# Kernel tuning notes

Hardware: AMD Instinct MI355X
Metric: run time of the kernel (lower is better)

The kernel has to match this reference:

```python
"""One layer of a hybrid diffusion / flow-matching backbone (parallel head groups: FNet-style Fourier mixing + differential attention, then a ConvGLU channel mixer), run for two request groups with shared weights.

Inputs:
  x_prompt (BATCH, SEQ, D_MODEL)            context tokens of new requests (modulated by c_ctx)
  x_sample (DEC_BATCH, DEC_SEQ, D_MODEL)    noisy latent grid tokens (row = t // GRID_W, col = t % GRID_W)
  cache_k  (DEC_BATCH, DEPTH, N_DIFF_HEADS, PAST_LEN, 2, DIFF_HEAD_DIM)  cached QK-normed context keys (k1|k2)
  cache_v  (DEC_BATCH, DEPTH, N_DIFF_HEADS, PAST_LEN, DIFF_V_DIM)       cached context values
  c (DEC_BATCH, D_MODEL) conditioning, c_ctx (D_MODEL,) learned context modulation vector, then weights.
Outputs (tuple):
  y_prompt (BATCH, SEQ, D_MODEL)
  y_sample (DEC_BATCH, DEC_SEQ, D_MODEL)
  new_k    (BATCH, DEPTH, N_DIFF_HEADS, SEQ, 2, DIFF_HEAD_DIM)
  new_v    (BATCH, DEPTH, N_DIFF_HEADS, SEQ, DIFF_V_DIM)
"""
import math
import jax, jax.numpy as jnp
from jax import lax

D_MODEL = 1024
BATCH = 16
SEQ = 256
DEPTH = 1
DEC_BATCH = 8
DEC_SEQ = 1024
PAST_LEN = 512

GRID_W = 64
N_DIFF_HEADS = 6
DIFF_HEAD_DIM = 64
DIFF_V_DIM = 2 * DIFF_HEAD_DIM
N_FOURIER_HEADS = 4
FOURIER_HEAD_DIM = 64
D_FOURIER = N_FOURIER_HEADS * FOURIER_HEAD_DIM
D_ATTN = N_DIFF_HEADS * DIFF_V_DIM
D_MIX = D_FOURIER + D_ATTN
D_QK = N_DIFF_HEADS * 2 * DIFF_HEAD_DIM
D_IN = D_FOURIER + 2 * D_QK + D_ATTN
D_FF = 2816
CONV_W = 3
ROPE_THETA = 10000.0
EPS = 1e-6
Q_BLOCK = 128


def rmsnorm(x, g):
    xf = x.astype(jnp.float32)
    y = xf * lax.rsqrt(jnp.mean(xf * xf, axis=-1, keepdims=True) + EPS)
    return (y * g.astype(jnp.float32)).astype(x.dtype)


def ada_modulation(cond, w_ada, b_ada):
    m = jax.nn.silu(cond) @ w_ada + b_ada
    return jnp.split(m[:, None, :], 6, axis=-1)


def axial_rope_tables(n_tokens):
    rows = n_tokens // GRID_W
    row = jnp.repeat(jnp.arange(rows, dtype=jnp.float32), GRID_W)
    col = jnp.tile(jnp.arange(GRID_W, dtype=jnp.float32), rows)
    n_freq = DIFF_HEAD_DIM // 4
    inv = ROPE_THETA ** (-jnp.arange(n_freq, dtype=jnp.float32) / n_freq)
    ang_r = (row[:, None] * inv)[:, None, :]
    ang_c = (col[:, None] * inv)[:, None, :]
    return (jnp.cos(ang_r), jnp.sin(ang_r), jnp.cos(ang_c), jnp.sin(ang_c))


def rope_half(x, cos, sin):
    x1, x2 = jnp.split(x, 2, axis=-1)
    cos = cos.astype(x.dtype)
    sin = sin.astype(x.dtype)
    return jnp.concatenate([x1 * cos - x2 * sin, x2 * cos + x1 * sin], axis=-1)


def apply_axial_rope(x, cos_r, sin_r, cos_c, sin_c):
    xr, xc = jnp.split(x, 2, axis=-1)
    return jnp.concatenate([rope_half(xr, cos_r, sin_r), rope_half(xc, cos_c, sin_c)], axis=-1)


def fourier_mix(xf):
    B, S, _ = xf.shape
    z = xf.reshape(B, S, N_FOURIER_HEADS, FOURIER_HEAD_DIM).astype(jnp.float32)
    y = jnp.fft.fftn(z, axes=(1, 3), norm='ortho').real
    return y.reshape(B, S, D_FOURIER).astype(xf.dtype)


def diff_attention(q, k, v, lam):
    B, H, Sq = q.shape[:3]
    nb = Sq // Q_BLOCK
    qb = q.reshape(B, H, nb, Q_BLOCK, 2, DIFF_HEAD_DIM).transpose(2, 0, 1, 3, 4, 5)
    scale = DIFF_HEAD_DIM ** -0.5

    def block(qblk):
        s = jnp.einsum('bhqcd,bhkcd->bhcqk', qblk, k).astype(jnp.float32) * scale
        p = jax.nn.softmax(s, axis=-1)
        a = p[:, :, 0] - lam * p[:, :, 1]
        return jnp.einsum('bhqk,bhkd->bhqd', a.astype(v.dtype), v)

    o = lax.map(block, qb)
    return o.transpose(1, 2, 0, 3, 4).reshape(B, H, Sq, DIFF_V_DIM)


def conv_glu(h, w_gate, w_up, conv_w, conv_b, w_down):
    g = h @ w_gate
    gp = jnp.pad(g, ((0, 0), (1, 1), (0, 0)))
    g = gp[:, :-2] * conv_w[0] + gp[:, 1:-1] * conv_w[1] + gp[:, 2:] * conv_w[2] + conv_b
    return (jax.nn.silu(g) * (h @ w_up)) @ w_down


def trunk_layer(x, cond, lp, layer_idx, rope, k_ctx, v_ctx):
    (n1, n2, w_ada, b_ada, w_in, qg, kg, lq1, lk1, lq2, lk2, subg, w_out,
     w_gate, w_up, conv_w, conv_b, w_down) = lp
    B, S, _ = x.shape
    shift1, scale1, gate1, shift2, scale2, gate2 = ada_modulation(cond, w_ada, b_ada)

    h = rmsnorm(x, n1) * (1 + scale1) + shift1
    proj = h @ w_in
    xf, q, k, v = jnp.split(proj, [D_FOURIER, D_FOURIER + D_QK, D_FOURIER + 2 * D_QK], axis=-1)
    q = rmsnorm(q.reshape(B, S, N_DIFF_HEADS, 2, DIFF_HEAD_DIM), qg).transpose(0, 2, 1, 3, 4)
    k = rmsnorm(k.reshape(B, S, N_DIFF_HEADS, 2, DIFF_HEAD_DIM), kg).transpose(0, 2, 1, 3, 4)
    v = v.reshape(B, S, N_DIFF_HEADS, DIFF_V_DIM).transpose(0, 2, 1, 3)
    if rope is not None:
        q = apply_axial_rope(q, *rope)
        k = apply_axial_rope(k, *rope)
    if k_ctx is not None:
        k_all = jnp.concatenate([k, k_ctx.astype(k.dtype)], axis=2)
        v_all = jnp.concatenate([v, v_ctx.astype(v.dtype)], axis=2)
    else:
        k_all, v_all = k, v
    lam_init = 0.8 - 0.6 * math.exp(-0.3 * layer_idx)
    lam = (jnp.exp(jnp.sum(lq1.astype(jnp.float32) * lk1.astype(jnp.float32)))
           - jnp.exp(jnp.sum(lq2.astype(jnp.float32) * lk2.astype(jnp.float32))) + lam_init)
    o = diff_attention(q, k_all, v_all, lam)
    o = rmsnorm(o, subg) * (1.0 - lam_init)
    o = o.transpose(0, 2, 1, 3).reshape(B, S, D_ATTN)
    mix = jnp.concatenate([fourier_mix(xf), o], axis=-1) @ w_out
    x = x + gate1 * mix

    h2 = rmsnorm(x, n2) * (1 + scale2) + shift2
    x = x + gate2 * conv_glu(h2, w_gate, w_up, conv_w, conv_b, w_down)
    return x, k, v


def setup_inputs(seed: int = 0) -> dict:
    key = jax.random.key(seed)
    ks = jax.random.split(key, 26)
    f32 = jnp.float32

    def nrm(k, shape, s):
        return jax.random.normal(k, shape, f32) * s

    return {
        'x_prompt': nrm(ks[0], (BATCH, SEQ, D_MODEL), 1.0),
        'x_sample': nrm(ks[1], (DEC_BATCH, DEC_SEQ, D_MODEL), 1.0),
        'cache_k': nrm(ks[2], (DEC_BATCH, DEPTH, N_DIFF_HEADS, PAST_LEN, 2, DIFF_HEAD_DIM), 1.0),
        'cache_v': nrm(ks[3], (DEC_BATCH, DEPTH, N_DIFF_HEADS, PAST_LEN, DIFF_V_DIM), 1.0),
        'c': nrm(ks[4], (DEC_BATCH, D_MODEL), 1.0),
        'c_ctx': nrm(ks[5], (D_MODEL,), 1.0),
        'norm1_g': 1.0 + nrm(ks[6], (DEPTH, D_MODEL), 0.02),
        'norm2_g': 1.0 + nrm(ks[7], (DEPTH, D_MODEL), 0.02),
        'w_ada': nrm(ks[8], (DEPTH, D_MODEL, 6 * D_MODEL), 0.5 * D_MODEL ** -0.5),
        'b_ada': nrm(ks[9], (DEPTH, 6 * D_MODEL), 0.02),
        'w_in': nrm(ks[10], (DEPTH, D_MODEL, D_IN), D_MODEL ** -0.5),
        'q_norm_g': 1.0 + nrm(ks[11], (DEPTH, DIFF_HEAD_DIM), 0.02),
        'k_norm_g': 1.0 + nrm(ks[12], (DEPTH, DIFF_HEAD_DIM), 0.02),
        'lam_q1': nrm(ks[13], (DEPTH, DIFF_HEAD_DIM), 0.1),
        'lam_k1': nrm(ks[14], (DEPTH, DIFF_HEAD_DIM), 0.1),
        'lam_q2': nrm(ks[15], (DEPTH, DIFF_HEAD_DIM), 0.1),
        'lam_k2': nrm(ks[16], (DEPTH, DIFF_HEAD_DIM), 0.1),
        'subln_g': 1.0 + nrm(ks[17], (DEPTH, DIFF_V_DIM), 0.02),
        'w_out': nrm(ks[18], (DEPTH, D_MIX, D_MODEL), D_MIX ** -0.5),
        'w_gate': nrm(ks[19], (DEPTH, D_MODEL, D_FF), D_MODEL ** -0.5),
        'w_up': nrm(ks[20], (DEPTH, D_MODEL, D_FF), D_MODEL ** -0.5),
        'conv_w': nrm(ks[21], (DEPTH, CONV_W, D_FF), CONV_W ** -0.5),
        'conv_b': nrm(ks[22], (DEPTH, D_FF), 0.02),
        'w_down': nrm(ks[23], (DEPTH, D_FF, D_MODEL), D_FF ** -0.5),
    }


def reference(x_prompt, x_sample, cache_k, cache_v, c, c_ctx,
              norm1_g, norm2_g, w_ada, b_ada, w_in, q_norm_g, k_norm_g,
              lam_q1, lam_k1, lam_q2, lam_k2, subln_g, w_out,
              w_gate, w_up, conv_w, conv_b, w_down):
    rope = axial_rope_tables(x_sample.shape[1])
    y_p = x_prompt
    y_s = x_sample
    k_list, v_list = [], []
    for i in range(DEPTH):
        lp = (norm1_g[i], norm2_g[i], w_ada[i], b_ada[i], w_in[i], q_norm_g[i], k_norm_g[i],
              lam_q1[i], lam_k1[i], lam_q2[i], lam_k2[i], subln_g[i], w_out[i],
              w_gate[i], w_up[i], conv_w[i], conv_b[i], w_down[i])
        y_p, k_i, v_i = trunk_layer(y_p, c_ctx[None, :], lp, i, None, None, None)
        k_list.append(k_i)
        v_list.append(v_i)
        y_s, _, _ = trunk_layer(y_s, c, lp, i, rope, cache_k[:, i], cache_v[:, i])
    new_k = jnp.stack(k_list, axis=1)
    new_v = jnp.stack(v_list, axis=1)
    return (y_p, y_s, new_k, new_v)
```

## Files before the change

kernel.hip:

```cpp
#include <hip/hip_runtime.h>
#include <cstdio>
#include <cstdint>

#ifndef MK_N_LAUNCHES
#define MK_N_LAUNCHES 1
#endif
#define LAS __attribute__((address_space(3)))
#define GAS __attribute__((address_space(1)))
typedef unsigned short bf16_t;
typedef short bf16x8 __attribute__((ext_vector_type(8)));
typedef short s16x4 __attribute__((ext_vector_type(4)));
typedef float f32x2 __attribute__((ext_vector_type(2)));
typedef float f32x4 __attribute__((ext_vector_type(4)));
typedef float f32x16 __attribute__((ext_vector_type(16)));
typedef unsigned u32x2 __attribute__((ext_vector_type(2)));
typedef unsigned u32x4 __attribute__((ext_vector_type(4)));
typedef __bf16 bf16x2_t __attribute__((ext_vector_type(2)));
typedef GAS unsigned gu32;
#define RLX_AGENT __ATOMIC_RELAXED, __HIP_MEMORY_SCOPE_AGENT
#define LDS_WAIT() asm volatile("s_waitcnt lgkmcnt(0)" ::: "memory")
#define VM_WAIT() asm volatile("s_waitcnt vmcnt(0)" ::: "memory")
__device__ __forceinline__ unsigned pk2(float lo, float hi) { f32x2 v = {lo, hi}; bf16x2_t b = __builtin_convertvector(v, bf16x2_t); return __builtin_bit_cast(unsigned, b); }
__device__ __forceinline__ bf16_t f2bf(float x) { return (bf16_t)(pk2(x, 0.f) & 0xffffu); }
__device__ __forceinline__ float wave_sum(float v) {
#pragma unroll
    for (int o = 1; o < 64; o <<= 1) v += __shfl_xor(v, o);
    return v;
}
__device__ __forceinline__ float wave_max(float v) {
#pragma unroll
    for (int o = 1; o < 64; o <<= 1) v = fmaxf(v, __shfl_xor(v, o));
    return v;
}

constexpr int DM = 1024, NTOK = 12288, NTOK_P = 4096, NH = 6;
constexpr int SP = 256, SS = 1024, SKS = 1536, PAST = 512;
constexpr int DIN = 2560, DFF = 2816, KOUT = 1280, NGU = 5632, NADA = 6144;
constexpr float EPS = 1e-6f;
constexpr float C2 = 0.125f * 1.4426950408889634f;
constexpr float ONE_M_LAMINIT = 0.8f, LAM_INIT = 0.2f;

constexpr size_t MiB = 1u << 20;
constexpr size_t WS_CTL = 0, CTL_ZERO_BYTES = 1 * MiB;
constexpr size_t WS_ADA = 1 * MiB;
constexpr size_t WS_BIAS2 = 1 * MiB + 256 * 1024;
constexpr size_t WS_ROPE = 1 * MiB + 512 * 1024;
constexpr size_t WS_SSQ = 2 * MiB;
constexpr size_t WS_WIN = 3 * MiB;
constexpr size_t WS_WOUT = 8 * MiB;
constexpr size_t WS_WGU = 11 * MiB;
constexpr size_t WS_WDN = 22 * MiB;
constexpr size_t WS_DFTS = 28 * MiB;
constexpr size_t WS_DFTP = 32 * MiB;
constexpr size_t WS_H = 33 * MiB;
constexpr size_t WS_XFT_P = 58 * MiB, WS_XFT_S = 60 * MiB;
constexpr size_t WS_Q_P = 64 * MiB, WS_Q_S = 70 * MiB;
constexpr size_t WS_K_P = 82 * MiB, WS_K_S = 88 * MiB;
constexpr size_t WS_V_P = 106 * MiB, WS_V_S = 112 * MiB;
constexpr size_t WS_MIX = 130 * MiB;
constexpr size_t WS_G = 58 * MiB, WS_U = 124 * MiB;
constexpr size_t WS_X1 = 190 * MiB;
constexpr size_t WS_END = 238 * MiB;
constexpr int CW_TMO = 0, CW_CODE = 1, CW_KMAX = 64, CW_BAR = 4096;

constexpr int RING_OFF = 0, RING_BYTES = 131072;
constexpr int ATT_WSC_OFF = RING_BYTES;
constexpr int LDSCTL_OFF = RING_BYTES + 2048, MISC_OFF = LDSCTL_OFF + 320;
constexpr int LDS_BYTES = 147456;
constexpr int NWAVES = 8;
namespace pg8 {
#define PG8_LAS __attribute__((address_space(3)))
typedef unsigned short bf16_t;
typedef short bf16x8 __attribute__((ext_vector_type(8)));
typedef float f32x4 __attribute__((ext_vector_type(4)));
typedef unsigned u32x4 __attribute__((ext_vector_type(4)));
constexpr int BM = 256, BK = 64, HALF = 128, HTB = HALF * BK * 2  , STAGE_BYTES = 8 * HTB, NXCD = 8, WGM = 8;

__host__ __device__ __forceinline__ int lds_byte(int r, int c) { const int st = (r >> 4) * 2 + (c >> 5), rr = r & 15, cc = c & 31, ob = rr * 64 + cc * 2; return st * 1024 + (ob ^ (((ob >> 9) & 1) << 5)); }
__host__ __device__ __forceinline__ void stage_rc(int b, int& R, int& C) { const int st = b / 1024, sb = b % 1024, swz = sb ^ (((sb >> 9) & 1) << 5); R = (st >> 1) * 16 + swz / 64; C = (st & 1) * 32 + (swz % 64) / 2; }
__host__ __device__ __forceinline__ int perm32(int rho) { const int n = rho >> 4, i = rho & 15; return 8 * (i >> 2) + 4 * n + (i & 3); }

struct Unit { int pm, pn; };
struct Gemm { const bf16_t* A; const bf16_t* Bt; int M, N, K; };

struct StaticOrder {
    int nM, nN, nwg, G, c;
    __host__ __device__ void init(int M, int N, int G_, int c_) { nM = M / BM; nN = N / BM; nwg = nM * nN; G = G_; c = c_; }
    __host__ __device__ bool next(int i, Unit& u) const {
        const long L = (long)i * G + c; if (L >= nwg) return false;
        int wgid = (int)L; { const int q = nwg / NXCD, r = nwg % NXCD, xcd = wgid % NXCD, off = wgid / NXCD; wgid = (xcd < r ? xcd * (q + 1) : r * (q + 1) + (xcd - r) * q) + off; }
        const int nig = WGM * nN, gid = wgid / nig, fm = gid * WGM, gsz = (nM - fm) < WGM ? (nM - fm) : WGM;
        u.pm = fm + ((wgid % nig) % gsz); u.pn = (wgid % nig) / gsz; return true;
    }
    __device__ __forceinline__ void a_ready(const Unit&) const {}
    __device__ __forceinline__ void done(const Unit&) const {}
};

__device__ __forceinline__ unsigned cvt_pk_bf16(float lo, float hi) { unsigned r; asm volatile("v_cvt_pk_bf16_f32 %0, %1, %2" : "=v"(r) : "v"(lo), "v"(hi)); return r; }
template <class Epi, class Sched, bool ALIGN_EPI = false, bool SP2 = false>
__device__ __forceinline__ void gemm_phase(PG8_LAS unsigned char* lds, const Gemm g, const Sched& S, const Epi& E) {
    const int tid = threadIdx.x, wid = __builtin_amdgcn_readfirstlane(tid >> 6), lane = tid & 63, wr = wid >> 2, wc = wid & 3, fr = lane & 15, fq = lane >> 4;
    const int K = g.K, nt = K / BK;
    unsigned voffA[2], voffB[2];
#pragma unroll
    for (int i = 0; i < 2; ++i) { int R, C; stage_rc(tid * 16 + i * 8192, R, C); const int Rb = Epi::PERM ? ((R & ~31) + perm32(R & 31)) : R;
        voffA[i] = (unsigned)(R * K + C) * 2u; voffB[i] = (unsigned)(Rb * K + C) * 2u; }
    const size_t kstep = (size_t)(BK * 2);
    const size_t hstep = (size_t)HALF * K * 2;
    const size_t tstep = 2 * hstep;
    const unsigned ldsw = (unsigned)wid * 1024u;
    const int aoff = lds_byte(wr * 64 + fr, fq * 8), boff = lds_byte(wc * 32 + fr, fq * 8);
#define PG8_SA(b, h) (((b) * 2 + (h)) * HTB)
#define PG8_SB(b, h) ((4 + (b) * 2 + (h)) * HTB)
#define PG8_STAGE(bufoff, gbase, voff) do { _Pragma("unroll") for (int _i = 0; _i < 2; ++_i) \
        __builtin_amdgcn_global_load_lds((const unsigned*)((const char*)(gbase) + (voff)[_i]), (PG8_LAS unsigned*)(lds + (bufoff) + ldsw + _i * 8192), 16, 0, 0); } while (0)
#define PG8_LDA(dst, b, h) do { _Pragma("unroll") for (int m = 0; m < 4; ++m) _Pragma("unroll") for (int k = 0; k < 2; ++k) dst[m][k] = *(const PG8_LAS bf16x8*)(lds + PG8_SA(b, h) + aoff + m * 2048 + k * 1024); } while (0)
#define PG8_LDB(dst, b, h) do { _Pragma("unroll") for (int n = 0; n < 2; ++n) _Pragma("unroll") for (int k = 0; k < 2; ++k) dst[n][k] = *(const PG8_LAS bf16x8*)(lds + PG8_SB(b, h) + boff + n * 2048 + k * 1024); } while (0)
#define PG8_MMA(ai, bj, At, Bt) do { __builtin_amdgcn_s_setprio(1); _Pragma("unroll") for (int m = 0; m < 4; ++m) _Pragma("unroll") for (int n = 0; n < 2; ++n) _Pragma("unroll") for (int k = 0; k < 2; ++k) \
        acc[ai][bj][m][n] = __builtin_amdgcn_mfma_f32_16x16x32_bf16(Bt[n][k], At[m][k], acc[ai][bj][m][n], 0, 0, 0); __builtin_amdgcn_s_setprio(0); } while (0)
#define PG8_WAIT_V(n) asm volatile("s_waitcnt vmcnt(" #n ")" ::: "memory")
#define PG8_WAIT_L(n) asm volatile("s_waitcnt lgkmcnt(" #n ")" ::: "memory")
#define PG8_BAR __builtin_amdgcn_s_barrier()
#define PG8_SCHED __builtin_amdgcn_sched_barrier(0)
    Unit cur, nxt; int ui = 0;
    if (!S.next(0, cur)) return;
    f32x4 acc[2][2][4][2];
#pragma unroll
    for (int a = 0; a < 2; ++a)
#pragma unroll
        for (int b = 0; b < 2; ++b)
#pragma unroll
            for (int m = 0; m < 4; ++m)
#pragma unroll
                for (int n = 0; n < 2; ++n) acc[a][b][m][n] = (f32x4){0.f, 0.f, 0.f, 0.f};
    bf16x8 At[4][2], B0[2][2], B1[2][2];
    const char* cA = (const char*)g.A + (size_t)cur.pm * tstep; const char* cB = (const char*)g.Bt + (size_t)cur.pn * tstep;
    S.a_ready(cur);
    if constexpr (SP2) {
        PG8_STAGE(PG8_SB(0, 0), cB, voffB); PG8_STAGE(PG8_SB(0, 1), cB + hstep, voffB); PG8_STAGE(PG8_SA(0, 0), cA, voffA); PG8_STAGE(PG8_SA(0, 1), cA + hstep, voffA);
        if (wr == 1) PG8_BAR;
        PG8_WAIT_V(2); PG8_BAR;
        PG8_STAGE(PG8_SB(1, 0), cB + kstep, voffB); PG8_STAGE(PG8_SA(1, 0), cA + kstep, voffA); PG8_STAGE(PG8_SB(1, 1), cB + hstep + kstep, voffB);
        PG8_WAIT_V(6); PG8_BAR;
// ... 518 lines not shown
                    for (int bj = 0; bj < 2; ++bj)
#pragma unroll
                        for (int n = 0; n < 2; ++n) v[bj][n] = v[bj][n] * rinv * g[bj][n];
                    if (!prompt) {
#pragma unroll
                        for (int bj = 0; bj < 2; ++bj) { const f32x4 t0 = rt[bj][0], t1 = rt[bj][1];
                            const float cs[4] = {t0[0], t0[2], t1[0], t1[2]}, sn[4] = {t0[1], t0[3], t1[1], t1[3]};
#pragma unroll
                            for (int e = 0; e < 4; ++e) { const float x1 = v[bj][0][e], x2 = v[bj][1][e]; v[bj][0][e] = x1 * cs[e] - x2 * sn[e]; v[bj][1][e] = x2 * cs[e] + x1 * sn[e]; } }
                    }
                    if (!isq && prompt) { float* nk = newk + ((size_t)((b * NH + head) * SP + s) * 2 + comp) * 64 + 4 * fq;
#pragma unroll
                        for (int bj = 0; bj < 2; ++bj)
#pragma unroll
                            for (int n = 0; n < 2; ++n) *(f32x4*)(nk + 32 * bj + 16 * n) = v[bj][n]; }
                    const float osc = isq ? C2 : 1.0f; bf16_t* drow = dst + (size_t)s * 64 + 4 * fq;
#pragma unroll
                    for (int bj = 0; bj < 2; ++bj)
#pragma unroll
                        for (int n = 0; n < 2; ++n) { const f32x4 x = v[bj][n] * osc; u32x2 w; w.x = pk2(x[0], x[1]); w.y = pk2(x[2], x[3]); *(u32x2*)(drow + 32 * bj + 16 * n) = w; }
                    asm volatile("" ::: "memory");
                }
            }
        } else {
            const int t = u.pn - 7;
#pragma unroll
            for (int bj = 0; bj < 2; ++bj) { const int head = 2 * t + bj;
                bf16_t* dst = (bf16_t*)(ws + (prompt ? WS_V_P : WS_V_S)) + ((size_t)(b * NH + head) * Sk) * 128 + 32 * wc + 8 * fq;
                float* nv = newv + ((size_t)(b * NH + head) * SP) * 128 + 32 * wc + 8 * fq;
#pragma unroll
                for (int ai = 0; ai < 2; ++ai)
#pragma unroll
                    for (int m = 0; m < 4; ++m) { const int s = s0 + 128 * ai + 64 * wr + 16 * m + fr; const f32x4 a = acc[ai][bj][m][0], c = acc[ai][bj][m][1];
                        u32x4 w; w.x = pk2(a[0], a[1]); w.y = pk2(a[2], a[3]); w.z = pk2(c[0], c[1]); w.w = pk2(c[2], c[3]); *(u32x4*)(dst + (size_t)s * 128) = w;
                        if (prompt) { *(f32x4*)(nv + (size_t)s * 128) = a; *(f32x4*)(nv + (size_t)s * 128 + 4) = c; } } }
        }
    }
};
struct EpiFourier {
    static constexpr bool PERM = false, AFTER_DRAIN = false;
    bf16_t* mix; int S, tok0;
    __device__ __forceinline__ void operator()(const f32x4 (&acc)[2][2][4][2], const Unit& u, int wr, int wc, int fr_, int fq_) const {
        int fr = fr_, fq = fq_; asm volatile("" : "+v"(fr), "+v"(fq));
        const int f0 = u.pm * 256, part = f0 >= S ? 1 : 0; const int k0 = f0 - part * S;
#pragma unroll
        for (int ai = 0; ai < 2; ++ai)
#pragma unroll
            for (int m = 0; m < 4; ++m) { bf16_t* rowp = mix + (size_t)(tok0 + u.pn * S + k0 + 128 * ai + 64 * wr + 16 * m + fr) * KOUT + part * 256 + 32 * wc + 4 * fq;
#pragma unroll
                for (int bj = 0; bj < 2; ++bj)
#pragma unroll
                    for (int n = 0; n < 2; ++n) { const f32x4 x = acc[ai][bj][m][n]; u32x2 w; w.x = pk2(x[0], x[1]); w.y = pk2(x[2], x[3]); *(u32x2*)(rowp + 128 * bj + 16 * n) = w; } }
    }
};
struct EpiOut {
    static constexpr bool PERM = false, AFTER_DRAIN = false;
    Params P;
    __device__ __forceinline__ void operator()(const f32x4 (&acc)[2][2][4][2], const Unit& u, int wr, int wc, int fr_, int fq_) const {
        int fr = fr_, fq = fq_; asm volatile("" : "+v"(fr), "+v"(fq));
        const float* ada = (const float*)(P.ws + WS_ADA) + (size_t)modrow_of_tile(u.pm) * NADA; bf16_t* x1s = (bf16_t*)(P.ws + WS_H); float* ssq = (float*)(P.ws + WS_SSQ);
        const int c0 = u.pn * 256 + 32 * wc + 8 * fq;
        f32x4 g1[2][2], md[2][2];
#pragma unroll
        for (int bj = 0; bj < 2; ++bj)
#pragma unroll
            for (int n = 0; n < 2; ++n) { const int c = c0 + 128 * bj + 4 * n; g1[bj][n] = *(const f32x4*)(ada + 2048 + c); md[bj][n] = *(const f32x4*)(P.n2 + c) * (*(const f32x4*)(ada + 4096 + c) + 1.0f); }
#pragma unroll
        for (int am = 0; am < 4; ++am) { const int ai = am >> 1;
            f32x4 xv[4][2][2];
#pragma unroll
            for (int m = 2 * (am & 1); m < 2 * (am & 1) + 2; ++m) { const int r = u.pm * 256 + 128 * ai + 64 * wr + 16 * m + fr; const float* xr = xrow_ptr(P, r) + c0;
#pragma unroll
                for (int bj = 0; bj < 2; ++bj) { xv[m][bj][0] = *(const f32x4*)(xr + 128 * bj); xv[m][bj][1] = *(const f32x4*)(xr + 128 * bj + 4); } }
#pragma unroll
            for (int m = 2 * (am & 1); m < 2 * (am & 1) + 2; ++m) { const int r = u.pm * 256 + 128 * ai + 64 * wr + 16 * m + fr; float* yr = (float*)(P.ws + WS_X1) + (size_t)r * DM + c0; bf16_t* hr = x1s + (size_t)r * DM + c0;
                float ss = 0.f;
#pragma unroll
                for (int bj = 0; bj < 2; ++bj) {
                    const f32x4 ya = xv[m][bj][0] + g1[bj][0] * acc[ai][bj][m][0], yb = xv[m][bj][1] + g1[bj][1] * acc[ai][bj][m][1];
                    *(f32x4*)(yr + 128 * bj) = ya; *(f32x4*)(yr + 128 * bj + 4) = yb;
                    ss += (ya[0] * ya[0] + ya[1] * ya[1]) + (ya[2] * ya[2] + ya[3] * ya[3]) + (yb[0] * yb[0] + yb[1] * yb[1]) + (yb[2] * yb[2] + yb[3] * yb[3]);
                    const f32x4 ha = ya * md[bj][0], hb = yb * md[bj][1]; u32x4 w; w.x = pk2(ha[0], ha[1]); w.y = pk2(ha[2], ha[3]); w.z = pk2(hb[0], hb[1]); w.w = pk2(hb[2], hb[3]); *(u32x4*)(hr + 128 * bj) = w; }
                ss += __shfl_xor(ss, 16); ss += __shfl_xor(ss, 32);
                if (fq == 0) ssq[(size_t)r * 16 + u.pn * 4 + wc] = ss; }
        }
    }
};
struct EpiGU {
    static constexpr bool PERM = false, AFTER_DRAIN = false;
    unsigned char* ws;
    __device__ __forceinline__ void operator()(const f32x4 (&acc)[2][2][4][2], const Unit& u, int wr, int wc, int fr_, int fq_) const {
        int fr = fr_, fq = fq_; asm volatile("" : "+v"(fr), "+v"(fq));
        const float* b2 = (const float*)(ws + WS_BIAS2) + (size_t)modrow_of_tile(u.pm) * NGU; const float* ssq = (const float*)(ws + WS_SSQ);
        bf16_t* Gb = (bf16_t*)(ws + WS_G); bf16_t* Ub = (bf16_t*)(ws + WS_U);
        const int f0 = u.pn * 128 + 32 * wc + 8 * fq;
        const f32x4 bg0 = *(const f32x4*)(b2 + f0), bg1 = *(const f32x4*)(b2 + f0 + 4), bu0 = *(const f32x4*)(b2 + DFF + f0), bu1 = *(const f32x4*)(b2 + DFF + f0 + 4);
#pragma unroll
        for (int ai = 0; ai < 2; ++ai) {
            f32x4 sv[4][4];
#pragma unroll
            for (int m = 0; m < 4; ++m) { const int r = u.pm * 256 + 128 * ai + 64 * wr + 16 * m + fr; const f32x4* sp = (const f32x4*)(ssq + (size_t)r * 16);
#pragma unroll
                for (int q = 0; q < 4; ++q) sv[m][q] = sp[q]; }
#pragma unroll
            for (int m = 0; m < 4; ++m) { const int r = u.pm * 256 + 128 * ai + 64 * wr + 16 * m + fr;
                const f32x4 s0 = sv[m][0], s1 = sv[m][1], s2 = sv[m][2], s3 = sv[m][3];
                const float tot = ((s0[0] + s0[1]) + (s0[2] + s0[3])) + ((s1[0] + s1[1]) + (s1[2] + s1[3])) + ((s2[0] + s2[1]) + (s2[2] + s2[3])) + ((s3[0] + s3[1]) + (s3[2] + s3[3]));
                const float rstd = rsqrtf(tot * (1.0f / DM) + EPS);
                const f32x4 ga = acc[ai][0][m][0] * rstd + bg0, gb = acc[ai][0][m][1] * rstd + bg1, ua = acc[ai][1][m][0] * rstd + bu0, ub = acc[ai][1][m][1] * rstd + bu1;
                u32x4 w; w.x = pk2(ga[0], ga[1]); w.y = pk2(ga[2], ga[3]); w.z = pk2(gb[0], gb[1]); w.w = pk2(gb[2], gb[3]); *(u32x4*)(Gb + (size_t)r * DFF + f0) = w;
                u32x4 z; z.x = pk2(ua[0], ua[1]); z.y = pk2(ua[2], ua[3]); z.z = pk2(ub[0], ub[1]); z.w = pk2(ub[2], ub[3]); *(u32x4*)(Ub + (size_t)r * DFF + f0) = z; }
        }
    }
};
struct EpiDown {
    static constexpr bool PERM = false, AFTER_DRAIN = false;
    unsigned char* ws; float* out;
    __device__ __forceinline__ void operator()(const f32x4 (&acc)[2][2][4][2], const Unit& u, int wr, int wc, int fr_, int fq_) const {
        int fr = fr_, fq = fq_; asm volatile("" : "+v"(fr), "+v"(fq));
        const float* ada = (const float*)(ws + WS_ADA) + (size_t)modrow_of_tile(u.pm) * NADA;
        const int c0 = u.pn * 256 + 32 * wc + 8 * fq;
        f32x4 g2[2][2];
#pragma unroll
        for (int bj = 0; bj < 2; ++bj)
#pragma unroll
            for (int n = 0; n < 2; ++n) g2[bj][n] = *(const f32x4*)(ada + 5120 + c0 + 128 * bj + 4 * n);
#pragma unroll
        for (int ai = 0; ai < 2; ++ai) {
            f32x4 yv[4][2][2];
#pragma unroll
            for (int m = 0; m < 4; ++m) { const float* yr = (const float*)(ws + WS_X1) + (size_t)(u.pm * 256 + 128 * ai + 64 * wr + 16 * m + fr) * DM + c0;
#pragma unroll
                for (int bj = 0; bj < 2; ++bj)
#pragma unroll
                    for (int n = 0; n < 2; ++n) yv[m][bj][n] = *(const f32x4*)(yr + 128 * bj + 4 * n); }
#pragma unroll
            for (int m = 0; m < 4; ++m) { float* yr = out + (size_t)(u.pm * 256 + 128 * ai + 64 * wr + 16 * m + fr) * DM + c0;
#pragma unroll
                for (int bj = 0; bj < 2; ++bj)
#pragma unroll
                    for (int n = 0; n < 2; ++n) *(f32x4*)(yr + 128 * bj + 4 * n) = yv[m][bj][n] + g2[bj][n] * acc[ai][bj][m][n]; }
        }
    }
};
struct OneUnitSched {
    int has; Unit u0;
    __device__ __forceinline__ bool next(int i, Unit& u) const { if (i > 0 || !has) return false; u = u0; return true; }
    __device__ __forceinline__ void a_ready(const Unit&) const {}
    __device__ __forceinline__ void done(const Unit&) const {}
};

__device__ __forceinline__ float bf_lo(unsigned w) { return __uint_as_float(w << 16); }
__device__ __forceinline__ float bf_hi(unsigned w) { return __uint_as_float(w & 0xffff0000u); }
__device__ __forceinline__ void p6_act(const Params& P, int tid, int G) {
    const bf16_t* Gb = (const bf16_t*)(P.ws + WS_G); bf16_t* Ub = (bf16_t*)(P.ws + WS_U);
    constexpr int CG = DFF / 8, RPC = 36;
    const int gt = blockIdx.x * 512 + tid, cg = gt % CG, r0 = (gt / CG) * RPC;
    if (r0 < NTOK) {
        const int r1 = (r0 + RPC < NTOK) ? r0 + RPC : NTOK, f0 = cg * 8;
        float w0[8], w1[8], w2[8], cb[8];
        { const f32x4 a0 = *(const f32x4*)(P.conv_w + f0), a1 = *(const f32x4*)(P.conv_w + f0 + 4), b0 = *(const f32x4*)(P.conv_w + DFF + f0), b1 = *(const f32x4*)(P.conv_w + DFF + f0 + 4);
          const f32x4 c0 = *(const f32x4*)(P.conv_w + 2 * DFF + f0), c1 = *(const f32x4*)(P.conv_w + 2 * DFF + f0 + 4), d0 = *(const f32x4*)(P.conv_b + f0), d1 = *(const f32x4*)(P.conv_b + f0 + 4);
#pragma unroll
          for (int i = 0; i < 4; ++i) { w0[i] = a0[i]; w0[4 + i] = a1[i]; w1[i] = b0[i]; w1[4 + i] = b1[i]; w2[i] = c0[i]; w2[4 + i] = c1[i]; cb[i] = d0[i]; cb[4 + i] = d1[i]; } }
        const u32x4 zero = {0u, 0u, 0u, 0u};
        u32x4 gp = r0 > 0 ? *(const u32x4*)(Gb + (size_t)(r0 - 1) * DFF + f0) : zero;
        u32x4 gc = *(const u32x4*)(Gb + (size_t)r0 * DFF + f0);
        for (int r = r0; r < r1; r += 4) {
            u32x4 gn[4], uu[4];
#pragma unroll
            for (int i = 0; i < 4; ++i) { const int rn = (r + 1 + i < NTOK) ? r + 1 + i : NTOK - 1; gn[i] = *(const u32x4*)(Gb + (size_t)rn * DFF + f0); uu[i] = *(const u32x4*)(Ub + (size_t)(r + i) * DFF + f0); }
#pragma unroll
            for (int i = 0; i < 4; ++i) { const int rr = r + i; const int sl = rr < NTOK_P ? (rr & 255) : ((rr - NTOK_P) & 1023); const int last = rr < NTOK_P ? 255 : 1023;
                const u32x4 gl = sl > 0 ? gp : zero, gr = sl < last ? gn[i] : zero;
                float res[8];
#pragma unroll
                for (int q = 0; q < 4; ++q) {
                    const float xl = bf_lo(gl[q]) * w0[2 * q] + bf_lo(gc[q]) * w1[2 * q] + bf_lo(gr[q]) * w2[2 * q] + cb[2 * q];
                    const float xh = bf_hi(gl[q]) * w0[2 * q + 1] + bf_hi(gc[q]) * w1[2 * q + 1] + bf_hi(gr[q]) * w2[2 * q + 1] + cb[2 * q + 1];
                    res[2 * q] = xl / (1.0f + __expf(-xl)) * bf_lo(uu[i][q]); res[2 * q + 1] = xh / (1.0f + __expf(-xh)) * bf_hi(uu[i][q]); }
                u32x4 o; o.x = pk2(res[0], res[1]); o.y = pk2(res[2], res[3]); o.z = pk2(res[4], res[5]); o.w = pk2(res[6], res[7]);
                *(u32x4*)(Ub + (size_t)rr * DFF + f0) = o;
                gp = gc; gc = gn[i]; }
        }
    }
}
constexpr int N_PHASES = 8;
constexpr int N_LAUNCHES = MK_N_LAUNCHES;
struct StridedSched {
    int n, first, stride, npm;
    __device__ __forceinline__ bool next(int i, Unit& u) const { const int idx = first + i * stride; if (idx >= n) return false; u.pm = idx % npm; u.pn = idx / npm; return true; }
    __device__ __forceinline__ void a_ready(const Unit&) const {}
    __device__ __forceinline__ void done(const Unit&) const {}
};
__device__ __forceinline__ bool attn_next(int vcu, int G, int i, int& kind, int& idx) {
    if (G == 256) {
        if (vcu < 128) { if (i >= 2) return false; kind = 0; idx = 2 * vcu + i; return true; }
        const int v = vcu - 128;
        if (i == 0) { kind = 0; idx = 256 + v; return true; }
        if (v < 64 || i > 3) return false;
        kind = 1; idx = 3 * (v - 64) + i - 1; return true;
    }
    const int l = vcu + i * G; if (l >= 576) return false;
    if (l < 384) { kind = 0; idx = l; } else { kind = 1; idx = l - 384; }
    return true;
}
__global__ void __launch_bounds__(NWAVES * 64, 2) mk_fwd(Params P) {
    extern __shared__ __attribute__((aligned(16))) unsigned char lds_raw[];
    LAS unsigned char* lds = (LAS unsigned char*)lds_raw;
    const int tid = threadIdx.x, lane = tid & 63, wave = __builtin_amdgcn_readfirstlane(tid >> 6);
    const int G = gridDim.x, bx = blockIdx.x, vcu = (G % 8 == 0) ? (bx % 8) * (G / 8) + bx / 8 : bx;
    volatile LAS unsigned* MISC = (volatile LAS unsigned*)(lds + MISC_OFF);
    unsigned char* ws = P.ws;
    unsigned* ctl = (unsigned*)(ws + WS_CTL);
    for (int u = tid; u < (LDS_BYTES - LDSCTL_OFF) / 4; u += NWAVES * 64) ((LAS unsigned*)(lds + LDSCTL_OFF))[u] = 0u;
    __syncthreads();
    XcdBarrier bar; bar.bar = ctl + CW_BAR + P.li * XCD_BAR_WORDS; bar.x = 0; bar.st = nullptr;
    if (N_LAUNCHES != N_PHASES) bar = xcd_barrier_post(ctl + CW_BAR + P.li * XCD_BAR_WORDS, MISC + 8);
#define GRID_BAR() do { if (N_LAUNCHES != N_PHASES) xcd_barrier(bar); } while (0)
    const int lo = P.ph_lo, hi = P.ph_hi;
#ifndef PHASE_MASK
#define PHASE_MASK 0xff
#endif
#define IN(k) (((PHASE_MASK >> (k)) & 1) && lo <= (k) && (k) < hi)
#define BOTH(k) (IN(k) && IN((k) + 1))

    if (IN(0)) { p0_prep(P, lds, tid, lane, wave, vcu, G); if (BOTH(0)) GRID_BAR(); }
    if (IN(1)) { p1_norm(P, lds, tid, lane, wave, vcu, G); if (BOTH(1)) GRID_BAR(); }
    if (IN(2)) {
        pg8::Gemm g{(const bf16_t*)(ws + WS_H), (const bf16_t*)(ws + WS_WIN), NTOK, DIN, DM}; pg8::StaticOrder S; S.init(NTOK, DIN, G, bx);
        EpiInProj E{ws, P.out + (size_t)NTOK * DM, P.out + (size_t)NTOK * DM + (size_t)16 * NH * SP * 128, P.qg, P.kg};
        pg8::gemm_phase<EpiInProj, pg8::StaticOrder, true, true>(lds + RING_OFF, g, S, E);
        if (BOTH(2)) GRID_BAR();
    }
    if (IN(3)) {
        float lam, negref;
        { const float a = wave_sum(P.lq1[lane] * P.lk1[lane]), b2 = wave_sum(P.lq2[lane] * P.lk2[lane]); lam = expf(a) - expf(b2) + LAM_INIT;
          const float gq = wave_max(fabsf(P.qg[lane])), gk = wave_max(fabsf(P.kg[lane]));
          const float kmax2 = __uint_as_float(__hip_atomic_load(ctl + CW_KMAX, RLX_AGENT)); const float kmax = fmaxf(8.0f * gk, sqrtf(kmax2));
          negref = -(C2 * 8.0f * gq * kmax * 1.01f + 0.25f); }
#ifndef ATTN_OFF
        for (int i = 0; ; ++i) {
            int kind, idx; if (!attn_next(vcu, G, i, kind, idx)) break;
            const int bh = kind ? idx >> 1 : idx >> 3, qb = kind ? idx & 1 : idx & 7, b = bh / NH, h = bh - b * NH;
            const int Sq = kind ? SP : SS, Sk = kind ? SP : SKS;
            const bf16_t* Qh = (const bf16_t*)(ws + (kind ? WS_Q_P : WS_Q_S)) + (size_t)bh * 2 * Sq * 64;
            const bf16_t* Kh = (const bf16_t*)(ws + (kind ? WS_K_P : WS_K_S)) + (size_t)bh * 2 * Sk * 64;
            const bf16_t* Vh = (const bf16_t*)(ws + (kind ? WS_V_P : WS_V_S)) + (size_t)bh * Sk * 128;
            bf16_t* outp = (bf16_t*)(ws + WS_MIX) + (size_t)((kind ? 0 : NTOK_P) + b * Sq) * KOUT + 512 + h * 128;
            attn::attn_unit(lds, Qh, Kh, Vh, Sq, Sk, qb * 128, outp, lam, negref, P.subg);
        }
#endif
#ifndef FOURIER_OFF
        __syncthreads();
        { pg8::Gemm g{(const bf16_t*)(ws + WS_DFTS), (const bf16_t*)(ws + WS_XFT_S), 2048, 2048, SS};
          StridedSched S = (G == 256) ? StridedSched{64, (vcu >= 128 && vcu < 192) ? vcu - 128 : 64, 64, 8} : StridedSched{64, vcu, G, 8};
          EpiFourier E{(bf16_t*)(ws + WS_MIX), SS, NTOK_P};
          pg8::gemm_phase<EpiFourier, StridedSched, true, true>(lds + RING_OFF, g, S, E); }
        __syncthreads();
        { pg8::Gemm g{(const bf16_t*)(ws + WS_DFTP), (const bf16_t*)(ws + WS_XFT_P), 512, 4096, SP};
          StridedSched S = (G == 256) ? StridedSched{32, (vcu >= 192 && vcu < 224) ? vcu - 192 : 32, 32, 2} : StridedSched{32, vcu, G, 2};
          EpiFourier E{(bf16_t*)(ws + WS_MIX), SP, 0};
          pg8::gemm_phase<EpiFourier, StridedSched, true, true>(lds + RING_OFF, g, S, E); }
#endif
        if (BOTH(3)) GRID_BAR();
    }
    if (IN(4)) {
        pg8::Gemm g{(const bf16_t*)(ws + WS_MIX), (const bf16_t*)(ws + WS_WOUT), NTOK, DM, KOUT}; pg8::StaticOrder S; S.init(NTOK, DM, G, bx);
        EpiOut E{P};
        pg8::gemm_phase<EpiOut, pg8::StaticOrder, true, true>(lds + RING_OFF, g, S, E);
        { const int nt4 = (NTOK / 256) * (DM / 256), nidle = G - nt4;
          if (nidle > 0) { if (bx >= nt4) ffn_weight_items(P, lds, lane, wave, (bx - nt4) * NWAVES + wave, nidle * NWAVES); }
          else ffn_weight_items(P, lds, lane, wave, bx * NWAVES + wave, G * NWAVES); }
        if (BOTH(4)) GRID_BAR();
    }
    if (IN(5)) {
        pg8::Gemm g{(const bf16_t*)(ws + WS_H), (const bf16_t*)(ws + WS_WGU), NTOK, NGU, DM}; pg8::StaticOrder S; S.init(NTOK, NGU, G, bx);
        EpiGU E{ws};
        pg8::gemm_phase<EpiGU, pg8::StaticOrder, true, true>(lds + RING_OFF, g, S, E);
        if (BOTH(5)) GRID_BAR();
    }
    if (IN(6)) { p6_act(P, tid, G); if (BOTH(6)) GRID_BAR(); }
    if (IN(7)) {
        pg8::Gemm g{(const bf16_t*)(ws + WS_U), (const bf16_t*)(ws + WS_WDN), NTOK, DM, DFF}; pg8::StaticOrder S; S.init(NTOK, DM, G, bx);
        EpiDown E{ws, P.out};
        pg8::gemm_phase<EpiDown, pg8::StaticOrder, true, true>(lds + RING_OFF, g, S, E);
    }
#undef IN
#undef BOTH
#undef GRID_BAR
}

extern "C" void kernel_launch(void* const* d_in, const int* in_sizes, int n_in, void* d_out, int out_size, void* d_ws, size_t ws_size, hipStream_t stream) {
    static int ok = 0;
    if (ok == 0) {
        if (n_in != 24 || ws_size < WS_END) { fprintf(stderr, "kernel_launch: expected 24 inputs and >= %zu bytes of workspace; got %d, %zu\n", (size_t)WS_END, n_in, ws_size); ok = -1; return; }
        if (hipFuncSetAttribute((const void*)mk_fwd, hipFuncAttributeMaxDynamicSharedMemorySize, LDS_BYTES) != hipSuccess) { fprintf(stderr, "kernel_launch: hipFuncSetAttribute failed\n"); ok = -1; return; }
        int per_cu = 0;
        if (hipOccupancyMaxActiveBlocksPerMultiprocessor(&per_cu, (const void*)mk_fwd, NWAVES * 64, LDS_BYTES) != hipSuccess || per_cu < 1) fprintf(stderr, "kernel_launch: note: occupancy query reports %d workgroups per CU\n", per_cu);
        (void)hipGetLastError();
        ok = 1;
    }
    if (ok < 0) return;
    (void)hipMemsetAsync((char*)d_ws + WS_CTL, 0, CTL_ZERO_BYTES, stream);
    Params a{};
    const float** pp = (const float**)&a;
    for (int i = 0; i < 24; ++i) pp[i] = (const float*)d_in[i];
    a.out = (float*)d_out; a.ws = (unsigned char*)d_ws;
#ifdef PROBE_PHASE
#ifndef PROBE_HI
#define PROBE_HI PROBE_PHASE
#endif
    const int nl = 2; const int plo[2] = {0, PROBE_PHASE}, phi[2] = {PROBE_HI + 1, N_PHASES};
#else
    const int nl = N_LAUNCHES; int plo[N_PHASES], phi[N_PHASES];
    for (int li = 0; li < N_LAUNCHES; ++li) { plo[li] = (N_LAUNCHES == 1) ? 0 : li; phi[li] = (N_LAUNCHES == 1) ? N_PHASES : li + 1; }
#endif
    for (int li = 0; li < nl; ++li) {
        a.ph_lo = plo[li]; a.ph_hi = phi[li]; a.li = li; a.pad = 0;
        hipLaunchKernelGGL(mk_fwd, dim3(256), dim3(NWAVES * 64), LDS_BYTES, stream, a);
        const hipError_t le = hipPeekAtLastError();
        if (le != hipSuccess) { fprintf(stderr, "kernel_launch: launch %d failed: %s\n", li, hipGetErrorName(le)); break; }
    }
}
```

Before: 599.5 us.

## Fuse depthwise conv and SiLU gating into gate/up GEMM epilogue with chained tile schedule

Result: faster. 558.8 us (-6.8%).

```diff
diff --git a/kernel.hip b/kernel.hip
--- a/kernel.hip
+++ b/kernel.hip
@@ -45,7 +45,7 @@
 constexpr size_t WS_ADA = 1 * MiB;
 constexpr size_t WS_BIAS2 = 1 * MiB + 256 * 1024;
 constexpr size_t WS_ROPE = 1 * MiB + 512 * 1024;
-constexpr size_t WS_SSQ = 2 * MiB;
+constexpr size_t WS_SSQ = 512 * 1024;
 constexpr size_t WS_WIN = 3 * MiB;
 constexpr size_t WS_WOUT = 8 * MiB;
 constexpr size_t WS_WGU = 11 * MiB;
@@ -58,7 +58,7 @@
 constexpr size_t WS_K_P = 82 * MiB, WS_K_S = 88 * MiB;
 constexpr size_t WS_V_P = 106 * MiB, WS_V_S = 112 * MiB;
 constexpr size_t WS_MIX = 130 * MiB;
-constexpr size_t WS_G = 58 * MiB, WS_U = 124 * MiB;
+constexpr size_t WS_U = 124 * MiB;
 constexpr size_t WS_X1 = 190 * MiB;
 constexpr size_t WS_END = 238 * MiB;
 constexpr int CW_TMO = 0, CW_CODE = 1, CW_KMAX = 64, CW_BAR = 4096;
@@ -743,36 +743,106 @@
                     ss += (ya[0] * ya[0] + ya[1] * ya[1]) + (ya[2] * ya[2] + ya[3] * ya[3]) + (yb[0] * yb[0] + yb[1] * yb[1]) + (yb[2] * yb[2] + yb[3] * yb[3]);
                     const f32x4 ha = ya * md[bj][0], hb = yb * md[bj][1]; u32x4 w; w.x = pk2(ha[0], ha[1]); w.y = pk2(ha[2], ha[3]); w.z = pk2(hb[0], hb[1]); w.w = pk2(hb[2], hb[3]); *(u32x4*)(hr + 128 * bj) = w; }
                 ss += __shfl_xor(ss, 16); ss += __shfl_xor(ss, 32);
-                if (fq == 0) ssq[(size_t)r * 16 + u.pn * 4 + wc] = ss; }
+                if (fq == 0) unsafeAtomicAdd(ssq + r, ss); }
         }
     }
 };
-struct EpiGU {
+template <int CTRL> __device__ __forceinline__ float dpp_f(float v) { return __builtin_bit_cast(float, __builtin_amdgcn_update_dpp(0, __builtin_bit_cast(int, v), CTRL, 0xf, 0xf, true)); }
+template <int CTRL> __device__ __forceinline__ f32x4 dpp4(f32x4 v) { return (f32x4){dpp_f<CTRL>(v[0]), dpp_f<CTRL>(v[1]), dpp_f<CTRL>(v[2]), dpp_f<CTRL>(v[3])}; }
+constexpr int DPP_SHR1 = 0x111, DPP_SHL1 = 0x101, DPP_MIRROR = 0x140;
+__device__ __forceinline__ f32x4 silu_mul4(f32x4 x, f32x4 u) {
+    f32x4 r;
+#pragma unroll
+    for (int e = 0; e < 4; ++e) r[e] = x[e] * u[e] * __builtin_amdgcn_rcpf(1.0f + __builtin_amdgcn_exp2f(-1.4426950408889634f * x[e]));
+    return r;
+}
+constexpr int XL_OFF = MISC_OFF + 128;
+struct EpiGUConv {
     static constexpr bool PERM = false, AFTER_DRAIN = false;
-    unsigned char* ws;
-    __device__ __forceinline__ void operator()(const f32x4 (&acc)[2][2][4][2], const Unit& u, int wr, int wc, int fr_, int fq_) const {
+    unsigned char* ws; const float* conv_w; const float* conv_b; LAS float* xl;
+    __device__ __forceinline__ void operator()(f32x4 (&acc)[2][2][4][2], const Unit& u, int wr, int wc, int fr_, int fq_) const {
         int fr = fr_, fq = fq_; asm volatile("" : "+v"(fr), "+v"(fq));
+        const bool prompt = u.pm < 16; const int i4 = (u.pm - 16) & 3; const bool first = prompt || i4 == 0, last = prompt || i4 == 3;
         const float* b2 = (const float*)(ws + WS_BIAS2) + (size_t)modrow_of_tile(u.pm) * NGU; const float* ssq = (const float*)(ws + WS_SSQ);
-        bf16_t* Gb = (bf16_t*)(ws + WS_G); bf16_t* Ub = (bf16_t*)(ws + WS_U);
+        bf16_t* Ab = (bf16_t*)(ws + WS_U);
         const int f0 = u.pn * 128 + 32 * wc + 8 * fq;
-        const f32x4 bg0 = *(const f32x4*)(b2 + f0), bg1 = *(const f32x4*)(b2 + f0 + 4), bu0 = *(const f32x4*)(b2 + DFF + f0), bu1 = *(const f32x4*)(b2 + DFF + f0 + 4);
-#pragma unroll
-        for (int ai = 0; ai < 2; ++ai) {
-            f32x4 sv[4][4];
-#pragma unroll
-            for (int m = 0; m < 4; ++m) { const int r = u.pm * 256 + 128 * ai + 64 * wr + 16 * m + fr; const f32x4* sp = (const f32x4*)(ssq + (size_t)r * 16);
-#pragma unroll
-                for (int q = 0; q < 4; ++q) sv[m][q] = sp[q]; }
-#pragma unroll
-            for (int m = 0; m < 4; ++m) { const int r = u.pm * 256 + 128 * ai + 64 * wr + 16 * m + fr;
-                const f32x4 s0 = sv[m][0], s1 = sv[m][1], s2 = sv[m][2], s3 = sv[m][3];
-                const float tot = ((s0[0] + s0[1]) + (s0[2] + s0[3])) + ((s1[0] + s1[1]) + (s1[2] + s1[3])) + ((s2[0] + s2[1]) + (s2[2] + s2[3])) + ((s3[0] + s3[1]) + (s3[2] + s3[3]));
-                const float rstd = rsqrtf(tot * (1.0f / DM) + EPS);
-                const f32x4 ga = acc[ai][0][m][0] * rstd + bg0, gb = acc[ai][0][m][1] * rstd + bg1, ua = acc[ai][1][m][0] * rstd + bu0, ub = acc[ai][1][m][1] * rstd + bu1;
-                u32x4 w; w.x = pk2(ga[0], ga[1]); w.y = pk2(ga[2], ga[3]); w.z = pk2(gb[0], gb[1]); w.w = pk2(gb[2], gb[3]); *(u32x4*)(Gb + (size_t)r * DFF + f0) = w;
-                u32x4 z; z.x = pk2(ua[0], ua[1]); z.y = pk2(ua[2], ua[3]); z.z = pk2(ub[0], ub[1]); z.w = pk2(ub[2], ub[3]); *(u32x4*)(Ub + (size_t)r * DFF + f0) = z; }
+        {
+            const f32x4 bg0 = *(const f32x4*)(b2 + f0), bg1 = *(const f32x4*)(b2 + f0 + 4), bu0 = *(const f32x4*)(b2 + DFF + f0), bu1 = *(const f32x4*)(b2 + DFF + f0 + 4);
+            float tot[2][4];
+#pragma unroll
+            for (int ai = 0; ai < 2; ++ai)
+#pragma unroll
+                for (int m = 0; m < 4; ++m) tot[ai][m] = ssq[u.pm * 256 + 128 * ai + 64 * wr + 16 * m + fr];
+#pragma unroll
+            for (int ai = 0; ai < 2; ++ai)
+#pragma unroll
+                for (int m = 0; m < 4; ++m) {
+                    const float rstd = rsqrtf(tot[ai][m] * (1.0f / DM) + EPS);
+                    acc[ai][0][m][0] = acc[ai][0][m][0] * rstd + bg0; acc[ai][0][m][1] = acc[ai][0][m][1] * rstd + bg1;
+                    acc[ai][1][m][0] = acc[ai][1][m][0] * rstd + bu0; acc[ai][1][m][1] = acc[ai][1][m][1] * rstd + bu1; }
         }
-    }
+        LAS float* E = xl; LAS float* C = xl + 1024;
+        const int eidx = (wc * 4 + fq) * 8;
+        if (fr == 0) {
+#pragma unroll
+            for (int ai = 0; ai < 2; ++ai) { LAS float* p = E + ((wr * 2 + ai) * 2 + 0) * 128 + eidx; *(LAS f32x4*)p = acc[ai][0][0][0]; *(LAS f32x4*)(p + 4) = acc[ai][0][0][1]; } }
+        if (fr == 15) {
+#pragma unroll
+            for (int ai = 0; ai < 2; ++ai) { LAS float* p = E + ((wr * 2 + ai) * 2 + 1) * 128 + eidx; *(LAS f32x4*)p = acc[ai][0][3][0]; *(LAS f32x4*)(p + 4) = acc[ai][0][3][1]; } }
+        const f32x4 z4 = {0.f, 0.f, 0.f, 0.f};
+        f32x4 c254[2] = {z4, z4}, c255[2] = {z4, z4}, cu[2] = {z4, z4};
+        if (!first && wr == 0) { const LAS float* cp = C + (wc * 4 + fq) * 24;
+            c254[0] = *(const LAS f32x4*)cp; c254[1] = *(const LAS f32x4*)(cp + 4); c255[0] = *(const LAS f32x4*)(cp + 8); c255[1] = *(const LAS f32x4*)(cp + 12); cu[0] = *(const LAS f32x4*)(cp + 16); cu[1] = *(const LAS f32x4*)(cp + 20); }
+        LDS_WAIT(); __builtin_amdgcn_s_barrier(); asm volatile("" ::: "memory");
+        if (!last && wr == 1) { LAS float* cp = C + (wc * 4 + fq) * 24;
+            if (fr == 14) { *(LAS f32x4*)cp = acc[1][0][3][0]; *(LAS f32x4*)(cp + 4) = acc[1][0][3][1]; }
+            if (fr == 15) { *(LAS f32x4*)(cp + 8) = acc[1][0][3][0]; *(LAS f32x4*)(cp + 12) = acc[1][0][3][1]; *(LAS f32x4*)(cp + 16) = acc[1][1][3][0]; *(LAS f32x4*)(cp + 20) = acc[1][1][3][1]; } }
+        f32x4 w0[2], w1[2], w2[2], cb[2];
+#pragma unroll
+        for (int n = 0; n < 2; ++n) { w0[n] = *(const f32x4*)(conv_w + f0 + 4 * n); w1[n] = *(const f32x4*)(conv_w + DFF + f0 + 4 * n); w2[n] = *(const f32x4*)(conv_w + 2 * DFF + f0 + 4 * n); cb[n] = *(const f32x4*)(conv_b + f0 + 4 * n); }
+        if (!first && wr == 0 && fr == 0) { u32x4 w;
+            const f32x4 a0 = silu_mul4(w0[0] * c254[0] + w1[0] * c255[0] + w2[0] * acc[0][0][0][0] + cb[0], cu[0]), a1 = silu_mul4(w0[1] * c254[1] + w1[1] * c255[1] + w2[1] * acc[0][0][0][1] + cb[1], cu[1]);
+            w.x = pk2(a0[0], a0[1]); w.y = pk2(a0[2], a0[3]); w.z = pk2(a1[0], a1[1]); w.w = pk2(a1[2], a1[3]); *(u32x4*)(Ab + (size_t)(u.pm * 256 - 1) * DFF + f0) = w; }
+#pragma unroll
+        for (int ai = 0; ai < 2; ++ai)
+#pragma unroll
+            for (int m = 0; m < 4; ++m) {
+                f32x4 pe[2], ne[2];
+                if (m == 0) { if (wr == 1) { const LAS float* p = E + ((0 * 2 + ai) * 2 + 1) * 128 + eidx; pe[0] = *(const LAS f32x4*)p; pe[1] = *(const LAS f32x4*)(p + 4); }
+                              else if (ai == 1) { const LAS float* p = E + ((1 * 2 + 0) * 2 + 1) * 128 + eidx; pe[0] = *(const LAS f32x4*)p; pe[1] = *(const LAS f32x4*)(p + 4); }
+                              else { pe[0] = c255[0]; pe[1] = c255[1]; } }
+                if (m == 3) { if (wr == 0) { const LAS float* p = E + ((1 * 2 + ai) * 2 + 0) * 128 + eidx; ne[0] = *(const LAS f32x4*)p; ne[1] = *(const LAS f32x4*)(p + 4); }
+                              else if (ai == 0) { const LAS float* p = E + ((0 * 2 + 1) * 2 + 0) * 128 + eidx; ne[0] = *(const LAS f32x4*)p; ne[1] = *(const LAS f32x4*)(p + 4); }
+                              else { ne[0] = z4; ne[1] = z4; } }
+                f32x4 a[2];
+#pragma unroll
+                for (int n = 0; n < 2; ++n) {
+                    const f32x4 g = acc[ai][0][m][n];
+                    const f32x4 pin = dpp4<DPP_SHR1>(g), nin = dpp4<DPP_SHL1>(g);
+                    const f32x4 pout = (m > 0) ? dpp4<DPP_MIRROR>(acc[ai][0][m > 0 ? m - 1 : 0][n]) : pe[n];
+                    const f32x4 nout = (m < 3) ? dpp4<DPP_MIRROR>(acc[ai][0][m < 3 ? m + 1 : 3][n]) : ne[n];
+                    const f32x4 gp = (fr == 0) ? pout : pin, gn = (fr == 15) ? nout : nin;
+                    a[n] = silu_mul4(w0[n] * gp + w1[n] * g + w2[n] * gn + cb[n], acc[ai][1][m][n]); }
+                const int r = u.pm * 256 + 128 * ai + 64 * wr + 16 * m + fr;
+                const bool deferred = !last && wr == 1 && ai == 1 && m == 3 && fr == 15;
+                if (!deferred) { u32x4 w; w.x = pk2(a[0][0], a[0][1]); w.y = pk2(a[0][2], a[0][3]); w.z = pk2(a[1][0], a[1][1]); w.w = pk2(a[1][2], a[1][3]); *(u32x4*)(Ab + (size_t)r * DFF + f0) = w; }
+            }
+    }
+};
+struct ChainSched {
+    int c, G;
+    __device__ __forceinline__ bool next(int i, Unit& u) const {
+        if (G == 256) {
+            if (c < 176) { if (i >= 4) return false; u.pm = 16 + 4 * (c / 22) + i; u.pn = c % 22; return true; }
+            const int t = (c - 176) + 80 * i; if (t >= 352) return false; u.pm = t / 22; u.pn = t % 22; return true;
+        }
+        const int ns = (c < 176) ? (175 - c) / G + 1 : 0;
+        if (i < 4 * ns) { const int q = c + (i >> 2) * G; u.pm = 16 + 4 * (q / 22) + (i & 3); u.pn = q % 22; return true; }
+        const int q = c + (ns + (i - 4 * ns)) * G; if (q >= 528) return false;
+        const int t = q - 176; u.pm = t / 22; u.pn = t % 22; return true;
+    }
+    __device__ __forceinline__ void a_ready(const Unit&) const {}
+    __device__ __forceinline__ void done(const Unit&) const {}
 };
 struct EpiDown {
     static constexpr bool PERM = false, AFTER_DRAIN = false;
@@ -811,41 +881,6 @@
     __device__ __forceinline__ void done(const Unit&) const {}
 };
 
-__device__ __forceinline__ float bf_lo(unsigned w) { return __uint_as_float(w << 16); }
-__device__ __forceinline__ float bf_hi(unsigned w) { return __uint_as_float(w & 0xffff0000u); }
-__device__ __forceinline__ void p6_act(const Params& P, int tid, int G) {
-    const bf16_t* Gb = (const bf16_t*)(P.ws + WS_G); bf16_t* Ub = (bf16_t*)(P.ws + WS_U);
-    constexpr int CG = DFF / 8, RPC = 36;
-    const int gt = blockIdx.x * 512 + tid, cg = gt % CG, r0 = (gt / CG) * RPC;
-    if (r0 < NTOK) {
-        const int r1 = (r0 + RPC < NTOK) ? r0 + RPC : NTOK, f0 = cg * 8;
-        float w0[8], w1[8], w2[8], cb[8];
-        { const f32x4 a0 = *(const f32x4*)(P.conv_w + f0), a1 = *(const f32x4*)(P.conv_w + f0 + 4), b0 = *(const f32x4*)(P.conv_w + DFF + f0), b1 = *(const f32x4*)(P.conv_w + DFF + f0 + 4);
-          const f32x4 c0 = *(const f32x4*)(P.conv_w + 2 * DFF + f0), c1 = *(const f32x4*)(P.conv_w + 2 * DFF + f0 + 4), d0 = *(const f32x4*)(P.conv_b + f0), d1 = *(const f32x4*)(P.conv_b + f0 + 4);
-#pragma unroll
-          for (int i = 0; i < 4; ++i) { w0[i] = a0[i]; w0[4 + i] = a1[i]; w1[i] = b0[i]; w1[4 + i] = b1[i]; w2[i] = c0[i]; w2[4 + i] = c1[i]; cb[i] = d0[i]; cb[4 + i] = d1[i]; } }
-        const u32x4 zero = {0u, 0u, 0u, 0u};
-        u32x4 gp = r0 > 0 ? *(const u32x4*)(Gb + (size_t)(r0 - 1) * DFF + f0) : zero;
-        u32x4 gc = *(const u32x4*)(Gb + (size_t)r0 * DFF + f0);
-        for (int r = r0; r < r1; r += 4) {
-            u32x4 gn[4], uu[4];
-#pragma unroll
-            for (int i = 0; i < 4; ++i) { const int rn = (r + 1 + i < NTOK) ? r + 1 + i : NTOK - 1; gn[i] = *(const u32x4*)(Gb + (size_t)rn * DFF + f0); uu[i] = *(const u32x4*)(Ub + (size_t)(r + i) * DFF + f0); }
-#pragma unroll
-            for (int i = 0; i < 4; ++i) { const int rr = r + i; const int sl = rr < NTOK_P ? (rr & 255) : ((rr - NTOK_P) & 1023); const int last = rr < NTOK_P ? 255 : 1023;
-                const u32x4 gl = sl > 0 ? gp : zero, gr = sl < last ? gn[i] : zero;
-                float res[8];
-#pragma unroll
-                for (int q = 0; q < 4; ++q) {
-                    const float xl = bf_lo(gl[q]) * w0[2 * q] + bf_lo(gc[q]) * w1[2 * q] + bf_lo(gr[q]) * w2[2 * q] + cb[2 * q];
-                    const float xh = bf_hi(gl[q]) * w0[2 * q + 1] + bf_hi(gc[q]) * w1[2 * q + 1] + bf_hi(gr[q]) * w2[2 * q + 1] + cb[2 * q + 1];
-                    res[2 * q] = xl / (1.0f + __expf(-xl)) * bf_lo(uu[i][q]); res[2 * q + 1] = xh / (1.0f + __expf(-xh)) * bf_hi(uu[i][q]); }
-                u32x4 o; o.x = pk2(res[0], res[1]); o.y = pk2(res[2], res[3]); o.z = pk2(res[4], res[5]); o.w = pk2(res[6], res[7]);
-                *(u32x4*)(Ub + (size_t)rr * DFF + f0) = o;
-                gp = gc; gc = gn[i]; }
-        }
-    }
-}
 constexpr int N_PHASES = 8;
 constexpr int N_LAUNCHES = MK_N_LAUNCHES;
 struct StridedSched {
@@ -936,12 +971,11 @@
         if (BOTH(4)) GRID_BAR();
     }
     if (IN(5)) {
-        pg8::Gemm g{(const bf16_t*)(ws + WS_H), (const bf16_t*)(ws + WS_WGU), NTOK, NGU, DM}; pg8::StaticOrder S; S.init(NTOK, NGU, G, bx);
-        EpiGU E{ws};
-        pg8::gemm_phase<EpiGU, pg8::StaticOrder, true, true>(lds + RING_OFF, g, S, E);
+        pg8::Gemm g{(const bf16_t*)(ws + WS_H), (const bf16_t*)(ws + WS_WGU), NTOK, NGU, DM}; ChainSched S{bx, G};
+        EpiGUConv E{ws, P.conv_w, P.conv_b, (LAS float*)(lds + XL_OFF)};
+        pg8::gemm_phase<EpiGUConv, ChainSched, true, true>(lds + RING_OFF, g, S, E);
         if (BOTH(5)) GRID_BAR();
     }
-    if (IN(6)) { p6_act(P, tid, G); if (BOTH(6)) GRID_BAR(); }
     if (IN(7)) {
         pg8::Gemm g{(const bf16_t*)(ws + WS_U), (const bf16_t*)(ws + WS_WDN), NTOK, DM, DFF}; pg8::StaticOrder S; S.init(NTOK, DM, G, bx);
         EpiDown E{ws, P.out};
```
